# Performance work log

Hardware: AMD Instinct MI355X
Metric: run time of the kernel (lower is better)

## Reference

```python
"""Hybrid YOCO-style decoder trunk.

Layers 0..N_A_LAYERS-1 (self-decoder): pre-RMSNorm -> S5 complex-diagonal state-space mixer
(64 channel groups of 16, each driving one 64-dim complex state, associative scan over
positions, Re(C x) + D u, GELU, GLU) -> residual; pre-RMSNorm -> SwiGLU FFN -> residual.
After the last S5 layer (including its FFN) one shared K/V for multi-head latent attention
is computed (low-rank compressed latent + decoupled rotary key, key QK-norm). Layers
N_A_LAYERS..DEPTH-1 (cross-decoder): pre-RMSNorm -> MLA queries (own low-rank q path,
query QK-norm, rotary) attending causally to the shared K/V -> output projection ->
residual; pre-RMSNorm -> SwiGLU FFN -> residual.

Inputs: x (BATCH, SEQ, D_MODEL) float32, positions (BATCH, SEQ) int32, weights.
Output: (BATCH, SEQ, D_MODEL).
"""
import math
import jax
import jax.numpy as jnp
from jax import lax

D_MODEL = 1024
BATCH = 32
SEQ = 2048
DEPTH = 4

N_A_LAYERS = max(1, DEPTH // 2)
N_B_LAYERS = DEPTH - N_A_LAYERS

SSM_GROUP = 16
SSM_GROUPS = D_MODEL // SSM_GROUP
SSM_STATE = 64
STEP_MIN = 1e-3
STEP_MAX = 1e-1

N_HEADS = 16
QK_NOPE_DIM = 64
QK_ROPE_DIM = 32
QK_DIM = QK_NOPE_DIM + QK_ROPE_DIM
V_DIM = 64
Q_LORA_RANK = 384
KV_LORA_RANK = 256
ROPE_THETA = 10000.0
Q_BLOCK = 128

D_FF = -(-8 * D_MODEL // (3 * 256)) * 256

EPS = 1e-6
NEG_INF = -1e30


def rms_norm(x, gain):
    xf = x.astype(jnp.float32)
    y = xf * lax.rsqrt(jnp.mean(xf * xf, axis=-1, keepdims=True) + EPS)
    return (y * gain.astype(jnp.float32)).astype(x.dtype)


def swiglu_ffn(h, w_gate_up, w_down):
    gate, up = jnp.split(h @ w_gate_up, 2, axis=-1)
    return (jax.nn.silu(gate) * up) @ w_down


def cmul(ar, ai, br, bi):
    return ar * br - ai * bi, ar * bi + ai * br


def s5_mixer(h, w_in, lam_re, lam_im, log_step, b_re, b_im, c_re, c_im, d_skip, w_glu):
    bsz, seq, _ = h.shape
    f32 = jnp.float32
    u = (h @ w_in).reshape(bsz, seq, SSM_GROUPS, SSM_GROUP).astype(f32)
    step = jnp.exp(log_step.astype(f32))[:, None]
    lr, li = lam_re.astype(f32), lam_im.astype(f32)
    decay = jnp.exp(lr * step)
    a_re, a_im = decay * jnp.cos(li * step), decay * jnp.sin(li * step)
    den = lr * lr + li * li
    f_re = ((a_re - 1.0) * lr + a_im * li) / den
    f_im = (a_im * lr - (a_re - 1.0) * li) / den
    br, bi = cmul(f_re[..., None], f_im[..., None], b_re.astype(f32), b_im.astype(f32))
    cr, ci = c_re.astype(f32), c_im.astype(f32)

    def combine(e_i, e_j):
        ar_i, ai_i, xr_i, xi_i = e_i
        ar_j, ai_j, xr_j, xi_j = e_j
        ar, ai = cmul(ar_j, ai_j, ar_i, ai_i)
        xr, xi = cmul(ar_j, ai_j, xr_i, xi_i)
        return ar, ai, xr + xr_j, xi + xi_j

    def scan_sequence(u_seq):
        bu_re = jnp.einsum('gnk,lgk->lgn', br, u_seq)
        bu_im = jnp.einsum('gnk,lgk->lgn', bi, u_seq)
        ar_seq = jnp.broadcast_to(a_re, bu_re.shape)
        ai_seq = jnp.broadcast_to(a_im, bu_im.shape)
        _, _, xr, xi = lax.associative_scan(combine, (ar_seq, ai_seq, bu_re, bu_im), axis=0)
        return jnp.einsum('gkn,lgn->lgk', cr, xr) - jnp.einsum('gkn,lgn->lgk', ci, xi)

    y = lax.map(scan_sequence, u)
    y = y + d_skip.astype(f32).reshape(SSM_GROUPS, SSM_GROUP) * u
    z = jax.nn.gelu(y.reshape(bsz, seq, D_MODEL)).astype(h.dtype)
    val, gate = jnp.split(z @ w_glu, 2, axis=-1)
    return val * jax.nn.sigmoid(gate)


def rope_tables(positions):
    inv_freq = ROPE_THETA ** (-jnp.arange(0, QK_ROPE_DIM, 2, dtype=jnp.float32) / QK_ROPE_DIM)
    ang = positions.astype(jnp.float32)[..., None] * inv_freq
    return jnp.cos(ang), jnp.sin(ang)


def apply_rope(x, cos, sin):
    x1, x2 = jnp.split(x.astype(jnp.float32), 2, axis=-1)
    return jnp.concatenate([x1 * cos - x2 * sin, x1 * sin + x2 * cos], axis=-1).astype(x.dtype)


def mla_shared_kv(h, w_kv_a, kv_a_norm, w_kv_b, k_nope_norm, k_rope_norm, cos, sin):
    bsz, seq, _ = h.shape
    ckv = h @ w_kv_a
    c_kv = rms_norm(ckv[..., :KV_LORA_RANK], kv_a_norm)
    k_rope = apply_rope(rms_norm(ckv[..., KV_LORA_RANK:], k_rope_norm), cos, sin)
    kv = (c_kv @ w_kv_b).reshape(bsz, seq, N_HEADS, QK_NOPE_DIM + V_DIM)
    k_nope = rms_norm(kv[..., :QK_NOPE_DIM], k_nope_norm)
    v = kv[..., QK_NOPE_DIM:]
    k_rope = jnp.broadcast_to(k_rope[:, :, None, :], (bsz, seq, N_HEADS, QK_ROPE_DIM))
    k = jnp.concatenate([k_nope, k_rope], axis=-1)
    return k.transpose(0, 2, 1, 3), v.transpose(0, 2, 1, 3)


def mla_queries(h, w_q_a, q_a_norm, w_q_b, q_nope_norm, q_rope_norm, cos, sin):
    bsz, seq, _ = h.shape
    c_q = rms_norm(h @ w_q_a, q_a_norm)
    q = (c_q @ w_q_b).reshape(bsz, seq, N_HEADS, QK_DIM)
    q_nope = rms_norm(q[..., :QK_NOPE_DIM], q_nope_norm)
    q_rope = apply_rope(rms_norm(q[..., QK_NOPE_DIM:], q_rope_norm),
                        cos[:, :, None, :], sin[:, :, None, :])
    return jnp.concatenate([q_nope, q_rope], axis=-1).transpose(0, 2, 1, 3)


def causal_block_attention(q, k, v):
    bsz, n_heads, seq, dk = q.shape
    dv = v.shape[-1]
    n_blocks = seq // Q_BLOCK
    q_blocks = q.reshape(bsz, n_heads, n_blocks, Q_BLOCK, dk).transpose(2, 0, 1, 3, 4)
    scale = 1.0 / math.sqrt(dk)
    key_pos = jnp.arange(seq)

    def one_block(args):
        q_blk, blk_idx = args
        s = jnp.einsum('bhqd,bhkd->bhqk', q_blk, k).astype(jnp.float32) * scale
        query_pos = blk_idx * Q_BLOCK + jnp.arange(Q_BLOCK)
        s = jnp.where(key_pos[None, :] <= query_pos[:, None], s, NEG_INF)
        p = jax.nn.softmax(s, axis=-1).astype(v.dtype)
        return jnp.einsum('bhqk,bhkd->bhqd', p, v)

    o = lax.map(one_block, (q_blocks, jnp.arange(n_blocks)))
    return o.transpose(1, 2, 0, 3, 4).reshape(bsz, n_heads, seq, dv)


def setup_inputs(seed: int = 0) -> dict:
    key = jax.random.key(seed)
    ks = jax.random.split(key, 32)
    f32 = jnp.float32

    def dense(k, shape, fan_in):
        return jax.random.normal(k, shape, f32) * fan_in ** -0.5

    def gain(k, shape):
        return 1.0 + 0.02 * jax.random.normal(k, shape, f32)

    na, nb = N_A_LAYERS, N_B_LAYERS
    g, n, kk = SSM_GROUPS, SSM_STATE, SSM_GROUP
    x = jax.random.normal(ks[0], (BATCH, SEQ, D_MODEL), f32)
    positions = (jnp.arange(SEQ, dtype=jnp.int32)[None, :]
                 + jax.random.randint(ks[1], (BATCH, 1), 0, SEQ, dtype=jnp.int32))
    mix_norm = gain(ks[2], (DEPTH, D_MODEL))
    ffn_norm = gain(ks[3], (DEPTH, D_MODEL))
    ffn_w_gate_up = dense(ks[4], (DEPTH, D_MODEL, 2 * D_FF), D_MODEL)
    ffn_w_down = dense(ks[5], (DEPTH, D_FF, D_MODEL), D_FF)
    ssm_w_in = dense(ks[6], (na, D_MODEL, D_MODEL), D_MODEL)
    ssm_lambda_re = -0.5 + 0.01 * jax.random.normal(ks[7], (na, g, n), f32)
    ssm_lambda_im = (jnp.pi * jnp.arange(n, dtype=f32)
                     + 0.01 * jax.random.normal(ks[8], (na, g, n), f32))
    ssm_log_step = jax.random.uniform(ks[9], (na, g), f32,
                                      minval=math.log(STEP_MIN), maxval=math.log(STEP_MAX))
    ssm_b_re = dense(ks[10], (na, g, n, kk), 2 * kk)
    ssm_b_im = dense(ks[11], (na, g, n, kk), 2 * kk)
    ssm_c_re = dense(ks[12], (na, g, kk, n), 2 * n)
    ssm_c_im = dense(ks[13], (na, g, kk, n), 2 * n)
    ssm_d = jax.random.normal(ks[14], (na, D_MODEL), f32)
    ssm_w_glu = dense(ks[15], (na, D_MODEL, 2 * D_MODEL), D_MODEL)
    kv_in_norm = gain(ks[16], (D_MODEL,))
    mla_w_kv_a = dense(ks[17], (D_MODEL, KV_LORA_RANK + QK_ROPE_DIM), D_MODEL)
    mla_kv_a_norm = gain(ks[18], (KV_LORA_RANK,))
    mla_w_kv_b = dense(ks[19], (KV_LORA_RANK, N_HEADS * (QK_NOPE_DIM + V_DIM)), KV_LORA_RANK)
    mla_k_nope_norm = gain(ks[20], (QK_NOPE_DIM,))
    mla_k_rope_norm = gain(ks[21], (QK_ROPE_DIM,))
    mla_w_q_a = dense(ks[22], (nb, D_MODEL, Q_LORA_RANK), D_MODEL)
    mla_q_a_norm = gain(ks[23], (nb, Q_LORA_RANK))
    mla_w_q_b = dense(ks[24], (nb, Q_LORA_RANK, N_HEADS * QK_DIM), Q_LORA_RANK)
    mla_q_nope_norm = gain(ks[25], (nb, QK_NOPE_DIM))
    mla_q_rope_norm = gain(ks[26], (nb, QK_ROPE_DIM))
    mla_w_o = dense(ks[27], (nb, N_HEADS * V_DIM, D_MODEL), N_HEADS * V_DIM)
    return {
        'x': x, 'positions': positions,
        'mix_norm': mix_norm, 'ffn_norm': ffn_norm,
        'ffn_w_gate_up': ffn_w_gate_up, 'ffn_w_down': ffn_w_down,
        'ssm_w_in': ssm_w_in, 'ssm_lambda_re': ssm_lambda_re, 'ssm_lambda_im': ssm_lambda_im,
        'ssm_log_step': ssm_log_step, 'ssm_b_re': ssm_b_re, 'ssm_b_im': ssm_b_im,
        'ssm_c_re': ssm_c_re, 'ssm_c_im': ssm_c_im, 'ssm_d': ssm_d, 'ssm_w_glu': ssm_w_glu,
        'kv_in_norm': kv_in_norm, 'mla_w_kv_a': mla_w_kv_a, 'mla_kv_a_norm': mla_kv_a_norm,
        'mla_w_kv_b': mla_w_kv_b, 'mla_k_nope_norm': mla_k_nope_norm,
        'mla_k_rope_norm': mla_k_rope_norm,
        'mla_w_q_a': mla_w_q_a, 'mla_q_a_norm': mla_q_a_norm, 'mla_w_q_b': mla_w_q_b,
        'mla_q_nope_norm': mla_q_nope_norm, 'mla_q_rope_norm': mla_q_rope_norm,
        'mla_w_o': mla_w_o,
    }


def reference(x, positions, mix_norm, ffn_norm, ffn_w_gate_up, ffn_w_down,
              ssm_w_in, ssm_lambda_re, ssm_lambda_im, ssm_log_step, ssm_b_re, ssm_b_im,
              ssm_c_re, ssm_c_im, ssm_d, ssm_w_glu,
              kv_in_norm, mla_w_kv_a, mla_kv_a_norm, mla_w_kv_b, mla_k_nope_norm,
              mla_k_rope_norm, mla_w_q_a, mla_q_a_norm, mla_w_q_b, mla_q_nope_norm,
              mla_q_rope_norm, mla_w_o):
    bsz, seq, _ = x.shape
    cos, sin = rope_tables(positions)
    k_shared, v_shared = None, None
    for layer in range(DEPTH):
        h = rms_norm(x, mix_norm[layer])
        if layer < N_A_LAYERS:
            i = layer
            x = x + s5_mixer(h, ssm_w_in[i], ssm_lambda_re[i], ssm_lambda_im[i], ssm_log_step[i],
                             ssm_b_re[i], ssm_b_im[i], ssm_c_re[i], ssm_c_im[i], ssm_d[i],
                             ssm_w_glu[i])
        else:
            j = layer - N_A_LAYERS
            if j == 0:
                k_shared, v_shared = mla_shared_kv(rms_norm(x, kv_in_norm), mla_w_kv_a,
                                                   mla_kv_a_norm, mla_w_kv_b, mla_k_nope_norm,
                                                   mla_k_rope_norm, cos, sin)
            q = mla_queries(h, mla_w_q_a[j], mla_q_a_norm[j], mla_w_q_b[j],
                            mla_q_nope_norm[j], mla_q_rope_norm[j], cos, sin)
            o = causal_block_attention(q, k_shared, v_shared)
            o = o.transpose(0, 2, 1, 3).reshape(bsz, seq, N_HEADS * V_DIM)
            x = x + o @ mla_w_o[j]
        x = x + swiglu_ffn(rms_norm(x, ffn_norm[layer]), ffn_w_gate_up[layer], ffn_w_down[layer])
    return x
```

## Files before the change

kernel.hip:

```cpp
#include <hip/hip_runtime.h>
#include <hip/hip_cooperative_groups.h>
#include <cstdio>
#include <cstdint>
namespace cg = cooperative_groups;

#define LAS __attribute__((address_space(3)))
typedef unsigned short bf16_t;
typedef short bf16x8 __attribute__((ext_vector_type(8)));
typedef float f32x4 __attribute__((ext_vector_type(4)));
typedef float f32x16 __attribute__((ext_vector_type(16)));
typedef unsigned u32x4 __attribute__((ext_vector_type(4)));
typedef unsigned u32x2 __attribute__((ext_vector_type(2)));
typedef float f32x2_t __attribute__((ext_vector_type(2)));
typedef __bf16 bf16x2_t __attribute__((ext_vector_type(2)));

constexpr int T = 65536, DM = 1024, SEQ = 2048, NB = 32, FF = 2816, NH = 16;
constexpr float EPS = 1e-6f;
constexpr float QSCALE = 0.14724444f;

constexpr size_t MiB = 1u << 20;
constexpr size_t WS_WIN = 0, WS_WGLU = 4 * MiB, WS_WGU = 12 * MiB, WS_WDN = 56 * MiB, WS_WQKVA = 78 * MiB, WS_WQA3 = 80 * MiB,
                 WS_WQB = 81 * MiB, WS_WKVB = 84 * MiB, WS_WO = 85 * MiB, WS_BTY = 90 * MiB, WS_BTP = 114 * MiB, WS_AC = 130 * MiB,
                 WS_ROPE = 131 * MiB, WS_SLOT = 139 * MiB, WS_SLOT2 = 147 * MiB, WS_XB = 155 * MiB,
                 WS_KF = 283 * MiB, WS_VT = 475 * MiB, WS_R = 603 * MiB, WS_END = 1024 * MiB;
// ... 154 lines not shown
            for (int m = 0; m < 4; ++m) { const int row = row0 + ai * HALF + m * 16; const float r = rs.get(row, fq);
#pragma unroll
                for (int bj = 0; bj < 2; ++bj) { const int col = colb + bj * HALF; const f32x4 v0 = acc[ai][bj][m][0] * r, v1 = acc[ai][bj][m][1] * r;
                    bf16_t* p = (MODE == 0) ? O + (size_t)row * ldc + col : O + ((size_t)(col >> 4) * 512 + (row >> 4)) * 384 + (row & 15) * 16 + (col & 15);
                    *(u32x4*)p = pack8(v0, v1);
                    if (SSQ) { float s = ssq8(v0, v1); s += __shfl_xor(s, 16); s += __shfl_xor(s, 32); if (fq == 0) ssq[(size_t)row * 32 + (u.pn * 2 + bj) * 4 + wc] = s; } }
                asm volatile("" ::: "memory"); }
    }
};
template <bool GLU> struct EpiRes {
    float* xout; bf16_t* xb; float* ssq; bool wf32;
    __device__ __forceinline__ void operator()(const f32x4 (&acc)[2][2][4][2], const Unit& u, int wr, int wc, int fr, int fq) const {
        { const int l_ = lane_id_opq(); fr = l_ & 15; fq = l_ >> 4; }
        const int row0 = u.pm * BM + wr * 64 + fr;
#pragma unroll
        for (int ai = 0; ai < 2; ++ai)
#pragma unroll
            for (int m = 0; m < 4; ++m) { const int row = row0 + ai * HALF + m * 16;
#pragma unroll
                for (int bj = 0; bj < (GLU ? 1 : 2); ++bj) { f32x4 v0, v1; int col, slot;
                    if (GLU) { col = u.pn * HALF + wc * 32 + 8 * fq; slot = u.pn * 4 + wc;
#pragma unroll
                        for (int e = 0; e < 4; ++e) { v0[e] = acc[ai][0][m][0][e] * sigmoidf_(acc[ai][1][m][0][e]); v1[e] = acc[ai][0][m][1][e] * sigmoidf_(acc[ai][1][m][1][e]); }
                    } else { col = u.pn * BM + bj * HALF + wc * 32 + 8 * fq; slot = (u.pn * 2 + bj) * 4 + wc; v0 = acc[ai][bj][m][0]; v1 = acc[ai][bj][m][1]; }
                    const size_t p = (size_t)row * DM + col; const u32x4 xw = *(const u32x4*)(xb + p);
                    const f32x4 x0 = (f32x4){bflo(xw.x), bfhi(xw.x), bflo(xw.y), bfhi(xw.y)} + v0, x1 = (f32x4){bflo(xw.z), bfhi(xw.z), bflo(xw.w), bfhi(xw.w)} + v1;
                    if (wf32) { *(f32x4*)(xout + p) = x0; *(f32x4*)(xout + p + 4) = x1; }
                    *(u32x4*)(xb + p) = pack8(x0, x1);
                    float s = ssq8(x0, x1); s += __shfl_xor(s, 16); s += __shfl_xor(s, 32); if (fq == 0) ssq[(size_t)row * 32 + slot] = s; }
                asm volatile("" ::: "memory"); }
    }
};
struct EpiSwiGLU {
    bf16_t* O; RowScale rs;
    __device__ __forceinline__ void operator()(const f32x4 (&acc)[2][2][4][2], const Unit& u, int wr, int wc, int fr, int fq) const {
        { const int l_ = lane_id_opq(); fr = l_ & 15; fq = l_ >> 4; }
        const int row0 = u.pm * BM + wr * 64 + fr, col = u.pn * HALF + wc * 32 + 8 * fq;
#pragma unroll
        for (int ai = 0; ai < 2; ++ai)
#pragma unroll
            for (int m = 0; m < 4; ++m) { const int row = row0 + ai * HALF + m * 16; const float r = rs.get(row, fq); f32x4 v0, v1;
#pragma unroll
                for (int e = 0; e < 4; ++e) { const float g0 = acc[ai][0][m][0][e] * r, g1 = acc[ai][0][m][1][e] * r;
                    v0[e] = g0 * sigmoidf_(g0) * (acc[ai][1][m][0][e] * r); v1[e] = g1 * sigmoidf_(g1) * (acc[ai][1][m][1][e] * r); }
                *(u32x4*)(O + (size_t)row * FF + col) = pack8(v0, v1); asm volatile("" ::: "memory"); }
    }
};
struct EpiSsmP {
    float* W;
    __device__ __forceinline__ void operator()(const f32x4 (&acc)[2][2][4][2], const Unit& u, int wr, int wc, int fr, int fq) const {
        { const int l_ = lane_id_opq(); fr = l_ & 15; fq = l_ >> 4; }
        const int row0 = u.pm * BM + wr * 64 + fr;
#pragma unroll
        for (int ai = 0; ai < 2; ++ai)
#pragma unroll
            for (int m = 0; m < 4; ++m) { const int row = row0 + ai * HALF + m * 16; float* p = W + ((size_t)u.pg * 512 + row) * 128 + wc * 32 + 8 * fq;
                *(f32x4*)p = acc[ai][0][m][0]; *(f32x4*)(p + 4) = acc[ai][0][m][1]; }
    }
};
struct EpiSsmY {
    const bf16_t* Ag; const float* dskip; bf16_t* z;
    __device__ __forceinline__ void operator()(const f32x4 (&acc)[2][2][4][2], const Unit& u, int wr, int wc, int fr, int fq) const {
        { const int l_ = lane_id_opq(); fr = l_ & 15; fq = l_ >> 4; }
        const int row0 = u.pm * BM + wr * 64 + fr, k0 = (fq & 1) * 8;
#pragma unroll
        for (int ai = 0; ai < 2; ++ai)
#pragma unroll
            for (int m = 0; m < 4; ++m) { const int row = row0 + ai * HALF + m * 16;
#pragma unroll
                for (int bj = 0; bj < 2; ++bj) { const int col = bj * HALF + wc * 32 + 8 * fq, t = col >> 4;
                    const u32x4 uw = *(const u32x4*)(Ag + ((size_t)u.pg * 512 + row) * 384 + col);
                    const f32x4 d0 = *(const f32x4*)(dskip + u.pg * 16 + k0), d1 = *(const f32x4*)(dskip + u.pg * 16 + k0 + 4);
                    f32x4 y0 = acc[ai][bj][m][0], y1 = acc[ai][bj][m][1];
                    y0[0] += d0[0] * bflo(uw.x); y0[1] += d0[1] * bfhi(uw.x); y0[2] += d0[2] * bflo(uw.y); y0[3] += d0[3] * bfhi(uw.y);
                    y1[0] += d1[0] * bflo(uw.z); y1[1] += d1[1] * bfhi(uw.z); y1[2] += d1[2] * bflo(uw.w); y1[3] += d1[3] * bfhi(uw.w);
#pragma unroll
                    for (int e = 0; e < 4; ++e) { y0[e] = gelu_tanh(y0[e]); y1[e] = gelu_tanh(y1[e]); }
                    *(u32x4*)(z + ((size_t)row * 16 + t) * DM + u.pg * 16 + k0) = pack8(y0, y1); asm volatile("" ::: "memory"); } }
    }
};
struct EpiHead {
    bf16_t* O; RowScale rs; const float* gn; const float* gr; const float* rc; const float* rsn; float osc; int pitch, hs;
    __device__ __forceinline__ void operator()(const f32x4 (&acc)[2][2][4][2], const Unit& u, int wr, int wc, int fr, int fq) const {
        { const int l_ = lane_id_opq(); fr = l_ & 15; fq = l_ >> 4; }
        const int row0 = u.pm * BM + wr * 64 + fr;
        if (u.pn < 4) { const int h = 4 * u.pn + wc;
#pragma unroll
            for (int ai = 0; ai < 2; ++ai)
#pragma unroll
                for (int m = 0; m < 4; ++m) { const int row = row0 + ai * HALF + m * 16; const float r = rs.get(row, fq);
                    const f32x4 a0 = acc[ai][0][m][0] * r, a1 = acc[ai][0][m][1] * r, b0 = acc[ai][1][m][0] * r, b1 = acc[ai][1][m][1] * r;
                    float s = ssq8(a0, a1) + ssq8(b0, b1); s += __shfl_xor(s, 16); s += __shfl_xor(s, 32);
                    const float rh = rsqrtf(s * (1.0f / 64) + EPS) * osc;
                    bf16_t* p = O + (size_t)row * pitch + h * hs + 8 * fq;
                    { const f32x4 g0 = *(const f32x4*)(gn + 8 * fq), g1 = *(const f32x4*)(gn + 8 * fq + 4); *(u32x4*)p = pack8(a0 * g0 * rh, a1 * g1 * rh); }
                    { const f32x4 g0 = *(const f32x4*)(gn + 32 + 8 * fq), g1 = *(const f32x4*)(gn + 32 + 8 * fq + 4); *(u32x4*)(p + 32) = pack8(b0 * g0 * rh, b1 * g1 * rh); }
                    asm volatile("" ::: "memory"); }
        } else { const int h = 8 * (u.pn - 4) + 2 * wc + (fq >> 1), i0 = (fq & 1) * 8;
#pragma unroll
            for (int ai = 0; ai < 2; ++ai)
#pragma unroll
                for (int m = 0; m < 4; ++m) { const int row = row0 + ai * HALF + m * 16; const float r = rs.get(row, fq);
                    f32x4 x1a = acc[ai][0][m][0] * r, x1b = acc[ai][0][m][1] * r, x2a = acc[ai][1][m][0] * r, x2b = acc[ai][1][m][1] * r;
                    float s = ssq8(x1a, x1b) + ssq8(x2a, x2b); s += __shfl_xor(s, 16);
                    const float rh = rsqrtf(s * (1.0f / 32) + EPS);
                    x1a = x1a * *(const f32x4*)(gr + i0) * rh; x1b = x1b * *(const f32x4*)(gr + i0 + 4) * rh; x2a = x2a * *(const f32x4*)(gr + 16 + i0) * rh; x2b = x2b * *(const f32x4*)(gr + 16 + i0 + 4) * rh;
                    const f32x4 ca = *(const f32x4*)(rc + (size_t)row * 16 + i0) * osc, cb = *(const f32x4*)(rc + (size_t)row * 16 + i0 + 4) * osc, sa = *(const f32x4*)(rsn + (size_t)row * 16 + i0) * osc, sb = *(const f32x4*)(rsn + (size_t)row * 16 + i0 + 4) * osc;
                    bf16_t* p = O + (size_t)row * pitch + h * hs + 64 + i0;
                    *(u32x4*)p = pack8(x1a * ca - x2a * sa, x1b * cb - x2b * sb);
                    *(u32x4*)(p + 16) = pack8(x1a * sa + x2a * ca, x1b * sb + x2b * cb);
                    asm volatile("" ::: "memory"); }
        }
    }
};
struct EpiVt {
    bf16_t* Vt; const float* slots2;
    __device__ __forceinline__ void operator()(const f32x4 (&acc)[2][2][4][2], const Unit& u, int wr, int wc, int fr, int fq) const {
        { const int l_ = lane_id_opq(); fr = l_ & 15; fq = l_ >> 4; }
        const int row0 = u.pm * BM + wr * 64 + fr;
#pragma unroll
        for (int bj = 0; bj < 2; ++bj) { const int tok0 = u.pn * BM + bj * HALF + wc * 32 + 8 * fq, b = tok0 >> 11, l = tok0 & 2047;
            float rt[8];
#pragma unroll
            for (int e = 0; e < 8; ++e) { const float* p = slots2 + (size_t)(tok0 + e) * 32 + 12; const f32x4 a = *(const f32x4*)p, b2 = *(const f32x4*)(p + 4);
                rt[e] = rsqrtf(((a[0] + a[1]) + (a[2] + a[3]) + (b2[0] + b2[1]) + (b2[2] + b2[3])) * (1.0f / 256) + EPS);
                if ((e & 1) == 1) asm volatile("" ::: "memory"); }
#pragma unroll
            for (int ai = 0; ai < 2; ++ai)
#pragma unroll
                for (int m = 0; m < 4; ++m) { const int row = row0 + ai * HALF + m * 16;
                    f32x4 v0 = acc[ai][bj][m][0], v1 = acc[ai][bj][m][1];
#pragma unroll
                    for (int e = 0; e < 4; ++e) { v0[e] *= rt[e]; v1[e] *= rt[4 + e]; }
                    *(u32x4*)(Vt + ((size_t)(b * 1024 + row)) * SEQ + l) = pack8(v0, v1); }
            asm volatile("" ::: "memory"); }
    }
};
}

struct Args { const float* in[N_IN]; float* out; unsigned char* ws; int ph_lo, ph_hi; };

__device__ __forceinline__ void sincos_rev(double rev, float& sn, float& cs) {
    const double fr = rev - rint(rev); const double q = rint(4.0 * fr); const double y = fr - 0.25 * q; const double x = 6.283185307179586 * y, x2 = x * x;
    const double s = x * (1.0 + x2 * (-1.0 / 6 + x2 * (1.0 / 120 + x2 * (-1.0 / 5040 + x2 * (1.0 / 362880 + x2 * (-1.0 / 39916800 + x2 * (1.0 / 6227020800.0)))))));
    const double c = 1.0 + x2 * (-0.5 + x2 * (1.0 / 24 + x2 * (-1.0 / 720 + x2 * (1.0 / 40320 + x2 * (-1.0 / 3628800 + x2 * (1.0 / 479001600.0 + x2 * (-1.0 / 87178291200.0)))))));
    const int qi = ((int)q) & 3;
    const double ss = (qi == 0) ? s : (qi == 1) ? c : (qi == 2) ? -s : -c;
    const double cc = (qi == 0) ? c : (qi == 1) ? -s : (qi == 2) ? -c : s;
    sn = (float)ss; cs = (float)cc;
}

__device__ __forceinline__ void tr_item(const float* W, int K, int N, const float* gain, bf16_t* dst, int ldk, int mode, int H, int drow0, LAS float* scr, int item, int lane) {
    const int nblk = N / 32, kb = item / nblk, nb = item % nblk, k0 = 64 * kb, n0 = 32 * nb;
#pragma unroll 8
    for (int i = 0; i < 32; ++i) { const int kk = 2 * i + (lane >> 5); float v = W[(size_t)(k0 + kk) * N + n0 + (lane & 31)]; if (gain) v *= gain[k0 + kk]; scr[kk * 33 + (lane & 31)] = v; }
    asm volatile("s_waitcnt lgkmcnt(0)" ::: "memory");
    int drow, extra16 = 0;
    if (mode == 0) drow = drow0 + n0;
    else if (mode == 1) { const int half = n0 / H, j = n0 % H; drow = drow0 + (j / 128) * 256 + half * 128 + (j % 128); }
    else if (mode == 2) { const int h = n0 / 128, part = (n0 % 128) / 32;
        drow = (part < 2) ? (h / 4) * 256 + part * 128 + (h % 4) * 32 : 1024 + h * 64 + (part - 2) * 32; }
    else { const int h = n0 / 96, part = (n0 % 96) / 32;
        if (part < 2) drow = (h / 4) * 256 + part * 128 + (h % 4) * 32; else { drow = 1024 + (h / 8) * 256 + ((h % 8) / 2) * 32 + (h % 2) * 16; extra16 = 112; } }
    const int c = lane & 7;
#pragma unroll
    for (int j = 0; j < 4; ++j) { const int n = (lane >> 3) + 8 * j; const LAS float* s = scr + (8 * c) * 33 + n;
        u32x4 o; o.x = cvtpk(s[0 * 33], s[1 * 33]); o.y = cvtpk(s[2 * 33], s[3 * 33]); o.z = cvtpk(s[4 * 33], s[5 * 33]); o.w = cvtpk(s[6 * 33], s[7 * 33]);
        *(u32x4*)(dst + (size_t)(drow + n + (n >= 16 ? extra16 : 0)) * ldk + k0 + 8 * c) = o; }
    asm volatile("s_waitcnt lgkmcnt(0)" ::: "memory");
}

__device__ __forceinline__ void ssm_precompute(const Args& a, LAS unsigned char* lds, int job, int tid_in) {
    const int tid = opq_v(tid_in), i = job >> 6, g = job & 63, ig = i * 64 + g;
    LAS float* apr = (LAS float*)lds;
    LAS float* api = apr + 17 * 64;
    LAS float* bbr = api + 17 * 64;
    LAS float* bbi = bbr + 1024;
    LAS float* ccr = bbi + 1024;
    LAS float* cci = ccr + 1024;
    LAS float* kern = cci + 1024;
    const float* lam_re = a.in[I_LRE] + (size_t)ig * 64; const float* lam_im = a.in[I_LIM] + (size_t)ig * 64;
    const double step = exp((double)a.in[I_LSTEP][ig]);
    __syncthreads();
    for (int idx = tid; idx < 17 * 64; idx += 512) { const int d = idx >> 6, n = idx & 63;
        const double lr = (double)lam_re[n], li = (double)lam_im[n];
        const double mag = exp(lr * step * d); float sn, cs; sincos_rev(li * step * d * 0.15915494309189535, sn, cs);
        apr[idx] = (float)(mag * cs); api[idx] = (float)(mag * sn); }
    for (int idx = tid; idx < 1024; idx += 512) { ccr[idx] = a.in[I_CRE][(size_t)ig * 1024 + idx]; cci[idx] = a.in[I_CIM][(size_t)ig * 1024 + idx]; }
    __syncthreads();
    for (int idx = tid; idx < 1024; idx += 512) { const int n = idx >> 4;
        const float lr = lam_re[n], li = lam_im[n], are = apr[64 + n], aim = api[64 + n], den = lr * lr + li * li;
        const float fre = ((are - 1.0f) * lr + aim * li) / den, fim = (aim * lr - (are - 1.0f) * li) / den;
        const float br = a.in[I_BRE][(size_t)ig * 1024 + idx], bi = a.in[I_BIM][(size_t)ig * 1024 + idx];
        bbr[idx] = fre * br - fim * bi; bbi[idx] = fre * bi + fim * br; }
    __syncthreads();
    for (int idx = tid; idx < 4096; idx += 512) { const int d = idx >> 8, k = (idx >> 4) & 15, kp = idx & 15; float s = 0.f;
        for (int n = 0; n < 64; ++n) { const float pr = apr[d * 64 + n], pi = api[d * 64 + n], br = bbr[n * 16 + kp], bi = bbi[n * 16 + kp];
            const float tr = pr * br - pi * bi, ti = pr * bi + pi * br; s += ccr[k * 64 + n] * tr - cci[k * 64 + n] * ti; }
        kern[idx] = s; }
    __syncthreads();
    bf16_t* bty = (bf16_t*)(a.ws + WS_BTY) + (size_t)ig * 256 * 384;
    for (int idx = tid; idx < 256 * 384; idx += 512) { const int row = idx / 384, col = idx % 384, t = row >> 4, k = row & 15; float v;
        if (col < 256) { const int j = col >> 4, kp = col & 15; v = (j <= t) ? kern[(t - j) * 256 + k * 16 + kp] : 0.f; }
        else if (col < 320) { const int n = col - 256; v = ccr[k * 64 + n] * apr[(t + 1) * 64 + n] - cci[k * 64 + n] * api[(t + 1) * 64 + n]; }
        else { const int n = col - 320; v = -(ccr[k * 64 + n] * api[(t + 1) * 64 + n] + cci[k * 64 + n] * apr[(t + 1) * 64 + n]); }
        bty[idx] = (bf16_t)(cvtpk(v, 0.f) & 0xffffu); }
    bf16_t* btp = (bf16_t*)(a.ws + WS_BTP) + (size_t)ig * 256 * 256;
    for (int idx = tid; idx < 256 * 256; idx += 512) { const int row = idx >> 8, col = idx & 255, j = col >> 4, kp = col & 15; float v = 0.f;
        if (row < 128) { const int n = row & 63; const float pr = apr[(15 - j) * 64 + n], pi = api[(15 - j) * 64 + n], br = bbr[n * 16 + kp], bi = bbi[n * 16 + kp];
            v = (row < 64) ? (pr * br - pi * bi) : (pr * bi + pi * br); }
        btp[idx] = (bf16_t)(cvtpk(v, 0.f) & 0xffffu); }
    float* ac = (float*)(a.ws + WS_AC) + (size_t)ig * 128;
    if (tid < 64) { ac[tid] = apr[16 * 64 + tid]; ac[64 + tid] = api[16 * 64 + tid]; }
    __syncthreads();
}

__device__ __forceinline__ void phase_setup(const Args& a, LAS unsigned char* lds, int tid_in) {
    const int tid = opq_v(tid_in), lane = tid & 63, wave = tid >> 6, G = opq_s(gridDim.x), bx = opq_s(blockIdx.x);
    for (int job = bx; job < 128; job += G) ssm_precompute(a, lds, job, tid_in);
    __syncthreads();
    LAS float* scr = (LAS float*)(lds + wave * 8448);
    const int gw = bx * 8 + wave, NGW = G * 8;
    unsigned char* ws = a.ws;
    constexpr int I_GU = 16 * 176, I_DN = 44 * 32, I_IN = 16 * 32, I_GL = 16 * 64, I_QA = 16 * 12, I_KVA = 16 * 9, I_QB = 6 * 48, I_KVB = 4 * 64, I_O = 16 * 32;
    constexpr int NITEMS = 4 * I_GU + 4 * I_DN + 2 * I_IN + 2 * I_GL + 2 * I_QA + I_KVA + 2 * I_QB + I_KVB + 2 * I_O;
    for (int it = gw; it < NITEMS; it += NGW) {
        int r = it;
        if (r < 4 * I_GU) { const int l = r / I_GU; tr_item(a.in[I_WGU] + (size_t)l * DM * 2 * FF, DM, 2 * FF, a.in[I_FFNN] + l * DM, (bf16_t*)(ws + WS_WGU) + (size_t)l * 2 * FF * DM, DM, 1, FF, 0, scr, r % I_GU, lane); continue; } r -= 4 * I_GU;
        if (r < 4 * I_DN) { const int l = r / I_DN; tr_item(a.in[I_WDN] + (size_t)l * FF * DM, FF, DM, nullptr, (bf16_t*)(ws + WS_WDN) + (size_t)l * DM * FF, FF, 0, 1, 0, scr, r % I_DN, lane); continue; } r -= 4 * I_DN;
        if (r < 2 * I_IN) { const int l = r / I_IN; tr_item(a.in[I_SWIN] + (size_t)l * DM * DM, DM, DM, a.in[I_MIXN] + l * DM, (bf16_t*)(ws + WS_WIN) + (size_t)l * DM * DM, DM, 0, 1, 0, scr, r % I_IN, lane); continue; } r -= 2 * I_IN;
        if (r < 2 * I_GL) { const int l = r / I_GL; tr_item(a.in[I_SGLU] + (size_t)l * DM * 2 * DM, DM, 2 * DM, nullptr, (bf16_t*)(ws + WS_WGLU) + (size_t)l * 2 * DM * DM, DM, 1, DM, 0, scr, r % I_GL, lane); continue; } r -= 2 * I_GL;
        if (r < I_QA) { tr_item(a.in[I_WQA], DM, 384, a.in[I_MIXN] + 2 * DM, (bf16_t*)(ws + WS_WQKVA), DM, 0, 1, 0, scr, r, lane); continue; } r -= I_QA;
        if (r < I_QA) { tr_item(a.in[I_WQA] + (size_t)DM * 384, DM, 384, a.in[I_MIXN] + 3 * DM, (bf16_t*)(ws + WS_WQA3), DM, 0, 1, 0, scr, r, lane); continue; } r -= I_QA;
        if (r < I_KVA) { tr_item(a.in[I_WKVA], DM, 288, a.in[I_KVINN], (bf16_t*)(ws + WS_WQKVA), DM, 0, 1, 384, scr, r, lane); continue; } r -= I_KVA;
        if (r < 2 * I_QB) { const int l = r / I_QB; tr_item(a.in[I_WQB] + (size_t)l * 384 * 1536, 384, 1536, a.in[I_QAN] + l * 384, (bf16_t*)(ws + WS_WQB) + (size_t)l * 1536 * 384, 384, 3, 1, 0, scr, r % I_QB, lane); continue; } r -= 2 * I_QB;
        if (r < I_KVB) { tr_item(a.in[I_WKVB], 256, 2048, a.in[I_KVAN], (bf16_t*)(ws + WS_WKVB), 256, 2, 1, 0, scr, r, lane); continue; } r -= I_KVB;
        { const int l = r / I_O; tr_item(a.in[I_WO] + (size_t)l * DM * DM, DM, DM, nullptr, (bf16_t*)(ws + WS_WO) + (size_t)l * DM * DM, DM, 0, 1, 0, scr, r % I_O, lane); }
    }
    { const int gt = bx * 512 + tid, NT_ = G * 512;
      u32x4* p0 = (u32x4*)((bf16_t*)(ws + WS_WQKVA) + (size_t)672 * DM); for (int i = gt; i < 96 * DM / 8; i += NT_) p0[i] = (u32x4){0u, 0u, 0u, 0u};
      u32x4* p1 = (u32x4*)((bf16_t*)(ws + WS_WQA3) + (size_t)384 * DM); for (int i = gt; i < 128 * DM / 8; i += NT_) p1[i] = (u32x4){0u, 0u, 0u, 0u};
      float* rc = (float*)(ws + WS_ROPE); float* rsn = rc + (size_t)T * 16; const int* pos = (const int*)a.in[I_POS];
      for (int i = gt; i < T * 16; i += NT_) { const int tok = i >> 4, f = i & 15; double inv = 1.0; for (int q = 0; q < f; ++q) inv *= 0.5623413251903491;
          float sn, cs; sincos_rev((double)pos[tok] * inv * 0.15915494309189535, sn, cs); rc[i] = cs; rsn[i] = sn; } }
    { const float* x = a.in[I_X]; bf16_t* xb = (bf16_t*)(ws + WS_XB); float* slots = (float*)(ws + WS_SLOT);
      for (int row = gw; row < T; row += NGW) { const f32x4* xr = (const f32x4*)(x + (size_t)row * DM) + lane; float s = 0.f;
#pragma unroll
          for (int j = 0; j < 4; ++j) { const f32x4 v = xr[64 * j]; s += (v[0] * v[0] + v[1] * v[1]) + (v[2] * v[2] + v[3] * v[3]);
              u32x2 w; w.x = cvtpk(v[0], v[1]); w.y = cvtpk(v[2], v[3]); *((u32x2*)(xb + (size_t)row * DM) + lane + 64 * j) = w; }
          s += __shfl_xor(s, 1); if ((lane & 1) == 0) slots[(size_t)row * 32 + (lane >> 1)] = s; } }
}

__device__ __forceinline__ void phase_scan(const Args& a, int layer, int tid_in) {
    const int bx_ = opq_s(blockIdx.x), gx = bx_ & 7;
    const float* W = (const float*)(a.ws + loff_(gx, L_WST)); bf16_t* Ag = (bf16_t*)(a.ws + loff_(gx, L_AG)); const float* ac = (const float*)(a.ws + WS_AC) + (size_t)layer * 64 * 128;
    for (int gt = (bx_ >> 3) * 512 + opq_v(tid_in); gt < 4 * 64 * 64; gt += 32 * 512) {
        const int n = gt & 63, g = (gt >> 6) & 63, b = gt >> 12;
        const float ar = ac[g * 128 + n], ai = ac[g * 128 + 64 + n]; float sr = 0.f, si = 0.f;
        const size_t row0 = (size_t)g * 512 + (size_t)b * 128;
        const float* w = W + row0 * 128 + n; bf16_t* o = Ag + row0 * 384 + 256 + n;
#pragma unroll 8
        for (int m = 0; m < 128; ++m) { const float wr_ = w[(size_t)m * 128], wi_ = w[(size_t)m * 128 + 64];
            o[(size_t)m * 384] = (bf16_t)(cvtpk(sr, 0.f) & 0xffffu); o[(size_t)m * 384 + 64] = (bf16_t)(cvtpk(si, 0.f) & 0xffffu);
            const float nr = ar * sr - ai * si + wr_, ni = ar * si + ai * sr + wi_; sr = nr; si = ni; }
    }
}

__device__ __forceinline__ void phase_krope(const Args& a, int tid_in) {
    unsigned char* ws = a.ws;
    const int bx_ = opq_s(blockIdx.x), gx = bx_ & 7;
    const bf16_t* qkva = (const bf16_t*)(ws + voff(gx, L_QKVA, 1536)); const float* slots2 = (const float*)(ws + WS_SLOT2);
    bf16_t* KR = (bf16_t*)(ws + voff(gx, L_KR, 64)); const float* rc = (const float*)(ws + WS_ROPE); const float* rsn = rc + (size_t)T * 16;
    const float* gkr = a.in[I_KROPEN];
    for (int gt = (bx_ >> 3) * 512 + opq_v(tid_in); gt < (int)GTOK * 4; gt += 32 * 512) { const int tok = gx * (int)GTOK + (gt >> 2), qd = gt & 3;
        const u32x2 w1 = *(const u32x2*)(qkva + (size_t)tok * 768 + 640 + 4 * qd), w2 = *(const u32x2*)(qkva + (size_t)tok * 768 + 656 + 4 * qd);
        const float r = rsqrtf(slots2[(size_t)tok * 32 + 20] * (1.0f / 32) + EPS);
        const float x1[4] = {bflo(w1.x), bfhi(w1.x), bflo(w1.y), bfhi(w1.y)}, x2[4] = {bflo(w2.x), bfhi(w2.x), bflo(w2.y), bfhi(w2.y)}; float o1[4], o2[4];
#pragma unroll
        for (int e = 0; e < 4; ++e) { const int i = 4 * qd + e; const float a1 = x1[e] * r * gkr[i], a2 = x2[e] * r * gkr[16 + i], c = rc[(size_t)tok * 16 + i], s = rsn[(size_t)tok * 16 + i];
            o1[e] = a1 * c - a2 * s; o2[e] = a1 * s + a2 * c; }
        u32x2 p1, p2; p1.x = cvtpk(o1[0], o1[1]); p1.y = cvtpk(o1[2], o1[3]); p2.x = cvtpk(o2[0], o2[1]); p2.y = cvtpk(o2[2], o2[3]);
        *(u32x2*)(KR + (size_t)tok * 32 + 4 * qd) = p1; *(u32x2*)(KR + (size_t)tok * 32 + 16 + 4 * qd) = p2; }
}

__device__ __forceinline__ int crow(int r, int hi) { return (r & 3) + 8 * (r >> 2) + 4 * hi; }
constexpr int AT_KROW = 208, AT_KBUF = 64 * AT_KROW, AT_VROW = 136, AT_VBUF = 64 * AT_VROW, AT_VOFF = 2 * AT_KBUF;
template <bool FIXED>
__device__ __forceinline__ void attn_unit(LAS unsigned char* lds, const bf16_t* Q, const bf16_t* Kf, const bf16_t* KR, const bf16_t* Vt, bf16_t* O, int b, int h, int qb, int tid_in, float negB) {
    const int tid = opq_v(tid_in), lane = tid & 63, r32 = lane & 31, hi = lane >> 5; const int wid = __builtin_amdgcn_readfirstlane(tid >> 6);
    const int q0 = qb * 256; const size_t rowbase = (size_t)b * SEQ;
    const int qabs = q0 + wid * 32 + r32;
    bf16x8 qf[6];
    { const bf16_t* qp = Q + (rowbase + qabs) * 1536 + h * 96 + hi * 8;
#pragma unroll
      for (int s = 0; s < 6; ++s) qf[s] = *(const bf16x8*)(qp + 16 * s); }
    const int NT_ = (q0 + 256) / 64;
    const int kr0 = tid / 12, kp0 = tid % 12, kr1 = (512 + tid) / 12, kp1 = (512 + tid) % 12; const bool k2 = tid < 256;
    const bf16_t* kg0 = (kp0 < 8) ? Kf + (rowbase + kr0) * 1024 + h * 64 + kp0 * 8 : KR + (rowbase + kr0) * 32 + (kp0 - 8) * 8;
    const bf16_t* kg1 = (kp1 < 8) ? Kf + (rowbase + kr1) * 1024 + h * 64 + kp1 * 8 : KR + (rowbase + kr1) * 32 + (kp1 - 8) * 8;
    const size_t ks0 = (kp0 < 8) ? (size_t)64 * 1024 : (size_t)64 * 32, ks1 = (kp1 < 8) ? (size_t)64 * 1024 : (size_t)64 * 32;
    const int kl0 = kr0 * AT_KROW + kp0 * 16, kl1 = kr1 * AT_KROW + kp1 * 16;
    const int vd = tid >> 3, vp = tid & 7;
    const bf16_t* vg = Vt + ((size_t)(b * NH + h) * 64 + vd) * SEQ + vp * 8;
    const int vl = AT_VOFF + vd * AT_VROW + vp * 16;
    u32x4 kreg0, kreg1 = (u32x4){0u, 0u, 0u, 0u}, vreg;
    kreg0 = *(const u32x4*)kg0; if (k2) kreg1 = *(const u32x4*)kg1; vreg = *(const u32x4*)vg;
    *(LAS u32x4*)(lds + kl0) = kreg0; if (k2) *(LAS u32x4*)(lds + kl1) = kreg1;
    *(LAS u32x2*)(lds + vl) = (u32x2){vreg.x, vreg.y}; *(LAS u32x2*)(lds + vl + 8) = (u32x2){vreg.z, vreg.w};
    __syncthreads();
    float m_run = -1e30f, l_run = 0.f; f32x16 o0, o1, cinit;
#pragma unroll
    for (int r = 0; r < 16; ++r) { o0[r] = 0.f; o1[r] = 0.f; cinit[r] = FIXED ? negB : 0.f; }
    for (int t = 0; t < NT_; ++t) {
        const bool pre = (t + 1 < NT_);
        if (pre) { kreg0 = *(const u32x4*)(kg0 + (size_t)(t + 1) * ks0); if (k2) kreg1 = *(const u32x4*)(kg1 + (size_t)(t + 1) * ks1); vreg = *(const u32x4*)(vg + (t + 1) * 64); }
        const int kv0 = t * 64;
        if (kv0 <= q0 + wid * 32 + 31) {
            const LAS unsigned char* kb = lds + (t & 1) * AT_KBUF + r32 * AT_KROW + hi * 16;
            const LAS unsigned char* vb = lds + AT_VOFF + (t & 1) * AT_VBUF + r32 * AT_VROW + hi * 8;
            f32x16 s0, s1;
            { bf16x8 kf[12];
#pragma unroll
              for (int s = 0; s < 6; ++s) { kf[2 * s] = *(const LAS bf16x8*)(kb + s * 32); kf[2 * s + 1] = *(const LAS bf16x8*)(kb + 32 * AT_KROW + s * 32); }
              asm volatile("s_waitcnt lgkmcnt(0)" ::: "memory"); __builtin_amdgcn_sched_barrier(0);
#pragma unroll
              for (int s = 0; s < 6; ++s) { s0 = __builtin_amdgcn_mfma_f32_32x32x16_bf16(kf[2 * s], qf[s], s == 0 ? cinit : s0, 0, 0, 0); s1 = __builtin_amdgcn_mfma_f32_32x32x16_bf16(kf[2 * s + 1], qf[s], s == 0 ? cinit : s1, 0, 0, 0); } }
            __builtin_amdgcn_sched_barrier(0);
            u32x2 vf[16];
#pragma unroll
            for (int s = 0; s < 4; ++s) { vf[4 * s] = *(const LAS u32x2*)(vb + s * 32); vf[4 * s + 1] = *(const LAS u32x2*)(vb + s * 32 + 16);
                vf[4 * s + 2] = *(const LAS u32x2*)(vb + 32 * AT_VROW + s * 32); vf[4 * s + 3] = *(const LAS u32x2*)(vb + 32 * AT_VROW + s * 32 + 16); }
            if (kv0 + 63 > q0 + wid * 32) {
#pragma unroll
                for (int r = 0; r < 16; ++r) { const int kv = kv0 + crow(r, hi); if (kv > qabs) s0[r] = -1e30f; if (kv + 32 > qabs) s1[r] = -1e30f; }
            }
            if (FIXED) {
                float ps = 0.f;
#pragma unroll
                for (int r = 0; r < 16; ++r) { s0[r] = __builtin_amdgcn_exp2f(s0[r]); s1[r] = __builtin_amdgcn_exp2f(s1[r]); ps += s0[r] + s1[r]; }
                l_run += ps;
            } else {
                float mx = fmaxf(s0[0], s1[0]);
#pragma unroll
                for (int r = 1; r < 16; ++r) mx = fmaxf(mx, fmaxf(s0[r], s1[r]));
                mx = fmaxf(mx, __shfl_xor(mx, 32));
                const float m_new = fmaxf(m_run, mx), alpha = __builtin_amdgcn_exp2f(m_run - m_new); m_run = m_new;
                float ps = 0.f;
#pragma unroll
                for (int r = 0; r < 16; ++r) { s0[r] = __builtin_amdgcn_exp2f(s0[r] - m_new); s1[r] = __builtin_amdgcn_exp2f(s1[r] - m_new); ps += s0[r] + s1[r]; }
                l_run = l_run * alpha + ps;
#pragma unroll
                for (int r = 0; r < 16; ++r) { o0[r] *= alpha; o1[r] *= alpha; }
            }
            bf16x8 pk[4];
#pragma unroll
            for (int s = 0; s < 4; ++s) { u32x4 w;
#pragma unroll
                for (int e = 0; e < 4; ++e) { const int r = 8 * (s & 1) + 2 * e; w[e] = (s < 2) ? cvtpk(s0[r], s0[r + 1]) : cvtpk(s1[r], s1[r + 1]); }
                pk[s] = __builtin_bit_cast(bf16x8, w); }
            asm volatile("s_waitcnt lgkmcnt(0)" ::: "memory"); __builtin_amdgcn_sched_barrier(0);
#pragma unroll
            for (int s = 0; s < 4; ++s) {
                { const u32x4 w = (u32x4){vf[4 * s].x, vf[4 * s].y, vf[4 * s + 1].x, vf[4 * s + 1].y}; o0 = __builtin_amdgcn_mfma_f32_32x32x16_bf16(__builtin_bit_cast(bf16x8, w), pk[s], o0, 0, 0, 0); }
                { const u32x4 w = (u32x4){vf[4 * s + 2].x, vf[4 * s + 2].y, vf[4 * s + 3].x, vf[4 * s + 3].y}; o1 = __builtin_amdgcn_mfma_f32_32x32x16_bf16(__builtin_bit_cast(bf16x8, w), pk[s], o1, 0, 0, 0); }
            }
        }
        if (pre) { const int bo = ((t + 1) & 1); *(LAS u32x4*)(lds + bo * AT_KBUF + kl0) = kreg0; if (k2) *(LAS u32x4*)(lds + bo * AT_KBUF + kl1) = kreg1;
            *(LAS u32x2*)(lds + bo * AT_VBUF + vl) = (u32x2){vreg.x, vreg.y}; *(LAS u32x2*)(lds + bo * AT_VBUF + vl + 8) = (u32x2){vreg.z, vreg.w}; }
        __syncthreads();
    }
    const float lt = l_run + __shfl_xor(l_run, 32), inv = 1.0f / lt;
    bf16_t* op = O + (rowbase + qabs) * DM + h * 64 + 4 * hi;
#pragma unroll
    for (int g = 0; g < 4; ++g) { u32x2 w; w.x = cvtpk(o0[4 * g] * inv, o0[4 * g + 1] * inv); w.y = cvtpk(o0[4 * g + 2] * inv, o0[4 * g + 3] * inv); *(u32x2*)(op + 8 * g) = w;
        u32x2 w2; w2.x = cvtpk(o1[4 * g] * inv, o1[4 * g + 1] * inv); w2.y = cvtpk(o1[4 * g + 2] * inv, o1[4 * g + 3] * inv); *(u32x2*)(op + 32 + 8 * g) = w2; }
}
__device__ __forceinline__ float wave_max(float v) {
#pragma unroll
    for (int o = 1; o < 64; o <<= 1) v = fmaxf(v, __shfl_xor(v, o));
    return v;
}
__device__ __forceinline__ void phase_attn(const Args& a, LAS unsigned char* lds, int tid_in, int j) {
    const int gx_ = opq_s(blockIdx.x) & 7;
    const bf16_t* Q = (const bf16_t*)(a.ws + voff(gx_, L_QRAW, 3072)); const bf16_t* Kf = (const bf16_t*)(a.ws + voff(gx_, L_KF, 2048)); const bf16_t* KR = (const bf16_t*)(a.ws + voff(gx_, L_KR, 64)); const bf16_t* Vt = (const bf16_t*)(a.ws + voff(gx_, L_VT, 2048)); bf16_t* O = (bf16_t*)(a.ws + voff(gx_, L_O, 2048));
    float B;
    { const int lane = opq_v(tid_in) & 63;
      const float gqn = wave_max(fabsf(a.in[I_QNOPEN][j * 64 + lane])), gkn = wave_max(fabsf(a.in[I_KNOPEN][lane]));
      const float gqr = wave_max(fabsf(a.in[I_QROPEN][j * 32 + (lane & 31)])), gkr = wave_max(fabsf(a.in[I_KROPEN][lane & 31]));
      B = sqrtf(64.f * gqn * gqn + 32.f * gqr * gqr) * sqrtf(64.f * gkn * gkn + 32.f * gkr * gkr) * QSCALE * 1.02f; }
    const bool fixed = (B <= 40.0f);
    const int bx = opq_s(blockIdx.x); const int vcu = (bx & 7) * 32 + (bx >> 3);
    for (int p = vcu * 8; p < vcu * 8 + 8; ++p) {
        const int bh = p >> 2, s = p & 3;
        if (fixed) { attn_unit<true>(lds, Q, Kf, KR, Vt, O, bh / NH, bh % NH, 7 - s, tid_in, -B); attn_unit<true>(lds, Q, Kf, KR, Vt, O, bh / NH, bh % NH, s, tid_in, -B); }
        else { attn_unit<false>(lds, Q, Kf, KR, Vt, O, bh / NH, bh % NH, 7 - s, tid_in, 0.f); attn_unit<false>(lds, Q, Kf, KR, Vt, O, bh / NH, bh % NH, s, tid_in, 0.f); }
    }
}

#define XB_TMO      128
#define XB_XCNT(j)  (256  + 64 * (j))
#define XB_XSUB(j)  (1280 + 64 * (j))
#define XB_XGEN(j)  (2304 + 64 * (j))
#define XB_TOP      3328
// ... 166 lines not shown
```

Measured before the change: 8.085 ms.

## Split SSM precompute jobs in halves and batch setup-phase loads

The SSM precompute job is split into two halves, so the kernel/Bty construction and the Btp/ac construction run on different blocks and 256 jobs are spread across the grid instead of 128. The kernel contraction is restructured so each thread keeps 8 accumulators and reuses the C·B product across depth offsets. The weight-transpose and x-to-bf16 conversion loops now issue all global loads before use, to raise memory-level parallelism. Both halves still redo the shared LDS setup, and the extra register arrays add register pressure.

Result: no change. 7.969 ms (-1.4%).

```diff
diff --git a/kernel.hip b/kernel.hip
--- a/kernel.hip
+++ b/kernel.hip
@@ -330,8 +330,14 @@
 
 __device__ __forceinline__ void tr_item(const float* W, int K, int N, const float* gain, bf16_t* dst, int ldk, int mode, int H, int drow0, LAS float* scr, int item, int lane) {
     const int nblk = N / 32, kb = item / nblk, nb = item % nblk, k0 = 64 * kb, n0 = 32 * nb;
-#pragma unroll 8
-    for (int i = 0; i < 32; ++i) { const int kk = 2 * i + (lane >> 5); float v = W[(size_t)(k0 + kk) * N + n0 + (lane & 31)]; if (gain) v *= gain[k0 + kk]; scr[kk * 33 + (lane & 31)] = v; }
+    { float v[32];
+#pragma unroll
+      for (int i = 0; i < 32; ++i) { const int kk = 2 * i + (lane >> 5); v[i] = W[(size_t)(k0 + kk) * N + n0 + (lane & 31)]; }
+      if (gain) {
+#pragma unroll
+          for (int i = 0; i < 32; ++i) v[i] *= gain[k0 + 2 * i + (lane >> 5)]; }
+#pragma unroll
+      for (int i = 0; i < 32; ++i) scr[(2 * i + (lane >> 5)) * 33 + (lane & 31)] = v[i]; }
     asm volatile("s_waitcnt lgkmcnt(0)" ::: "memory");
     int drow, extra16 = 0;
     if (mode == 0) drow = drow0 + n0;
@@ -348,8 +354,8 @@
     asm volatile("s_waitcnt lgkmcnt(0)" ::: "memory");
 }
 
-__device__ __forceinline__ void ssm_precompute(const Args& a, LAS unsigned char* lds, int job, int tid_in) {
-    const int tid = opq_v(tid_in), i = job >> 6, g = job & 63, ig = i * 64 + g;
+__device__ __forceinline__ void ssm_precompute(const Args& a, LAS unsigned char* lds, int job2, int tid_in) {
+    const int tid = opq_v(tid_in), half = job2 >> 7, job = job2 & 127, i = job >> 6, g = job & 63, ig = i * 64 + g;
     LAS float* apr = (LAS float*)lds;
     LAS float* api = apr + 17 * 64;
     LAS float* bbr = api + 17 * 64;
@@ -372,10 +378,16 @@
         const float br = a.in[I_BRE][(size_t)ig * 1024 + idx], bi = a.in[I_BIM][(size_t)ig * 1024 + idx];
         bbr[idx] = fre * br - fim * bi; bbi[idx] = fre * bi + fim * br; }
     __syncthreads();
-    for (int idx = tid; idx < 4096; idx += 512) { const int d = idx >> 8, k = (idx >> 4) & 15, kp = idx & 15; float s = 0.f;
-        for (int n = 0; n < 64; ++n) { const float pr = apr[d * 64 + n], pi = api[d * 64 + n], br = bbr[n * 16 + kp], bi = bbi[n * 16 + kp];
-            const float tr = pr * br - pi * bi, ti = pr * bi + pi * br; s += ccr[k * 64 + n] * tr - cci[k * 64 + n] * ti; }
-        kern[idx] = s; }
+    if (half == 0) {
+    { const int k = (tid >> 4) & 15, kp = tid & 15, dh = tid >> 8; float s8[8];
+#pragma unroll
+      for (int it = 0; it < 8; ++it) s8[it] = 0.f;
+      for (int n = 0; n < 64; ++n) { const float br = bbr[n * 16 + kp], bi = bbi[n * 16 + kp], cr = ccr[k * 64 + n], ci = cci[k * 64 + n];
+          const float ur = cr * br - ci * bi, ui = cr * bi + ci * br;
+#pragma unroll
+          for (int it = 0; it < 8; ++it) { const int d = 2 * it + dh; s8[it] += apr[d * 64 + n] * ur - api[d * 64 + n] * ui; } }
+#pragma unroll
+      for (int it = 0; it < 8; ++it) kern[(2 * it + dh) * 256 + (tid & 255)] = s8[it]; }
     __syncthreads();
     bf16_t* bty = (bf16_t*)(a.ws + WS_BTY) + (size_t)ig * 256 * 384;
     for (int idx = tid; idx < 256 * 384; idx += 512) { const int row = idx / 384, col = idx % 384, t = row >> 4, k = row & 15; float v;
@@ -383,6 +395,7 @@
         else if (col < 320) { const int n = col - 256; v = ccr[k * 64 + n] * apr[(t + 1) * 64 + n] - cci[k * 64 + n] * api[(t + 1) * 64 + n]; }
         else { const int n = col - 320; v = -(ccr[k * 64 + n] * api[(t + 1) * 64 + n] + cci[k * 64 + n] * apr[(t + 1) * 64 + n]); }
         bty[idx] = (bf16_t)(cvtpk(v, 0.f) & 0xffffu); }
+    } else {
     bf16_t* btp = (bf16_t*)(a.ws + WS_BTP) + (size_t)ig * 256 * 256;
     for (int idx = tid; idx < 256 * 256; idx += 512) { const int row = idx >> 8, col = idx & 255, j = col >> 4, kp = col & 15; float v = 0.f;
         if (row < 128) { const int n = row & 63; const float pr = apr[(15 - j) * 64 + n], pi = api[(15 - j) * 64 + n], br = bbr[n * 16 + kp], bi = bbi[n * 16 + kp];
@@ -390,12 +403,13 @@
         btp[idx] = (bf16_t)(cvtpk(v, 0.f) & 0xffffu); }
     float* ac = (float*)(a.ws + WS_AC) + (size_t)ig * 128;
     if (tid < 64) { ac[tid] = apr[16 * 64 + tid]; ac[64 + tid] = api[16 * 64 + tid]; }
+    }
     __syncthreads();
 }
 
 __device__ __forceinline__ void phase_setup(const Args& a, LAS unsigned char* lds, int tid_in) {
     const int tid = opq_v(tid_in), lane = tid & 63, wave = tid >> 6, G = opq_s(gridDim.x), bx = opq_s(blockIdx.x);
-    for (int job = bx; job < 128; job += G) ssm_precompute(a, lds, job, tid_in);
+    for (int job = bx; job < 256; job += G) ssm_precompute(a, lds, job, tid_in);
     __syncthreads();
     LAS float* scr = (LAS float*)(lds + wave * 8448);
     const int gw = bx * 8 + wave, NGW = G * 8;
@@ -422,11 +436,17 @@
       for (int i = gt; i < T * 16; i += NT_) { const int tok = i >> 4, f = i & 15; double inv = 1.0; for (int q = 0; q < f; ++q) inv *= 0.5623413251903491;
           float sn, cs; sincos_rev((double)pos[tok] * inv * 0.15915494309189535, sn, cs); rc[i] = cs; rsn[i] = sn; } }
     { const float* x = a.in[I_X]; bf16_t* xb = (bf16_t*)(ws + WS_XB); float* slots = (float*)(ws + WS_SLOT);
-      for (int row = gw; row < T; row += NGW) { const f32x4* xr = (const f32x4*)(x + (size_t)row * DM) + lane; float s = 0.f;
-#pragma unroll
-          for (int j = 0; j < 4; ++j) { const f32x4 v = xr[64 * j]; s += (v[0] * v[0] + v[1] * v[1]) + (v[2] * v[2] + v[3] * v[3]);
-              u32x2 w; w.x = cvtpk(v[0], v[1]); w.y = cvtpk(v[2], v[3]); *((u32x2*)(xb + (size_t)row * DM) + lane + 64 * j) = w; }
-          s += __shfl_xor(s, 1); if ((lane & 1) == 0) slots[(size_t)row * 32 + (lane >> 1)] = s; } }
+      for (int row0 = gw; row0 < T; row0 += 4 * NGW) { f32x4 v[4][4];
+#pragma unroll
+          for (int q = 0; q < 4; ++q) { const f32x4* xr = (const f32x4*)(x + (size_t)(row0 + q * NGW) * DM) + lane;
+#pragma unroll
+              for (int j = 0; j < 4; ++j) v[q][j] = xr[64 * j]; }
+#pragma unroll
+          for (int q = 0; q < 4; ++q) { const int row = row0 + q * NGW; float s = 0.f;
+#pragma unroll
+              for (int j = 0; j < 4; ++j) { const f32x4 t = v[q][j]; s += (t[0] * t[0] + t[1] * t[1]) + (t[2] * t[2] + t[3] * t[3]);
+                  u32x2 w; w.x = cvtpk(t[0], t[1]); w.y = cvtpk(t[2], t[3]); *((u32x2*)(xb + (size_t)row * DM) + lane + 64 * j) = w; }
+              s += __shfl_xor(s, 1); if ((lane & 1) == 0) slots[(size_t)row * 32 + (lane >> 1)] = s; } } }
 }
 
 __device__ __forceinline__ void phase_scan(const Args& a, int layer, int tid_in) {
```
